# Kernel tuning notes

Hardware: AMD Instinct MI355X
Metric: run time of the kernel (lower is better)

The kernel has to match this reference:

```python
"""One layer of a hybrid autoregressive decoder trunk.

Layer (sandwich RMSNorm around every sub-layer, macaron half-step FFNs):
  x = x + 1/2 * PostNorm(SwiGLU_1(PreNorm(x)))
  x = x +       PostNorm(Mixer(PreNorm(x)))
  x = x + 1/2 * PostNorm(SwiGLU_2(PreNorm(x)))
Mixer = parallel head groups (Hymba style) behind ONE combined input projection:
  columns [0:512)     -> multi-scale causal pooling mixer (PoolFormer style), 4 channel groups,
                         trailing windows 2/4/8/16 via cumulative sums, minus the token,
                         per-group linear map, per-channel scale
  columns [512:1280)  -> sliding-window (128) GQA with per-head attention sinks (gpt-oss style),
                         8 query heads / 2 kv heads, head_dim 64, partial rotary (first 16 dims,
                         theta 500000), computed in banded 128-query blocks
  each group output is RMS-normalised, concatenated (1024 wide) and mapped by ONE output projection.
Inputs: x (BATCH, SEQ, D_MODEL) float32, positions (BATCH, SEQ) int32, per-layer weights stacked on a
leading DEPTH axis. Output: (BATCH, SEQ, D_MODEL).
"""
import jax, jax.numpy as jnp
from jax import lax

D_MODEL = 1024
BATCH = 4
SEQ = 8192
DEPTH = 1

POOL_WINDOWS = (2, 4, 8, 16)
POOL_WIDTH = D_MODEL // 2
POOL_GROUP = POOL_WIDTH // len(POOL_WINDOWS)
HEAD_DIM = 64
N_HEADS = (D_MODEL // 2) // HEAD_DIM
N_KV_HEADS = 2
ATTN_WIDTH = N_HEADS * HEAD_DIM
KV_WIDTH = N_KV_HEADS * HEAD_DIM
WINDOW = 128
BLOCK = 128
ROPE_THETA = 500000.0
ROT_DIM = HEAD_DIM // 4
MIX_WIDTH = POOL_WIDTH + ATTN_WIDTH
IN_WIDTH = POOL_WIDTH + ATTN_WIDTH + 2 * KV_WIDTH
D_FF = 2816
EPS = 1e-6
NEG_INF = -1e30


def rms_norm(x, g):
    xf = x.astype(jnp.float32)
    y = xf * lax.rsqrt(jnp.mean(xf * xf, axis=-1, keepdims=True) + EPS)
    return (y * g.astype(jnp.float32)).astype(x.dtype)


def swiglu(h, w_gu, w_down):
    gate, up = jnp.split(h @ w_gu, 2, axis=-1)
    return (jax.nn.silu(gate) * up) @ w_down


def pool_mix(u, w_pool, pool_scale):
    B, S, C = u.shape
    uf = u.astype(jnp.float32)
    cs = jnp.concatenate([jnp.zeros((B, 1, C), jnp.float32), jnp.cumsum(uf, axis=1)], axis=1)
    t = jnp.arange(S)
    outs = []
    for g, w in enumerate(POOL_WINDOWS):
        lo, hi = g * POOL_GROUP, (g + 1) * POOL_GROUP
        start = jnp.maximum(t + 1 - w, 0)
        cnt = (t + 1 - start).astype(jnp.float32)
        csg = cs[:, :, lo:hi]
        mean = (csg[:, 1:] - csg[:, start]) / cnt[None, :, None]
        outs.append(mean - uf[:, :, lo:hi])
    d = jnp.stack(outs, axis=2).astype(u.dtype)
    y = jnp.einsum('bsgc,gcd->bsgd', d, w_pool).reshape(B, S, POOL_WIDTH)
    return y * pool_scale


def apply_partial_rope(x, cos, sin):
    half = ROT_DIM // 2
    x1, x2 = x[..., :half], x[..., half:ROT_DIM]
    rot = jnp.concatenate([x1 * cos - x2 * sin, x2 * cos + x1 * sin], axis=-1)
    return jnp.concatenate([rot, x[..., ROT_DIM:]], axis=-1)


def swa_with_sinks(q, k, v, sinks):
    B, S = q.shape[0], q.shape[1]
    nb = S // BLOCK
    G = N_HEADS // N_KV_HEADS
    qb = q.reshape(B, nb, BLOCK, N_KV_HEADS, G, HEAD_DIM)
    pad = ((0, 0), (BLOCK, 0), (0, 0), (0, 0))
    kp = jnp.pad(k, pad).reshape(B, nb + 1, BLOCK, N_KV_HEADS, HEAD_DIM)
    vp = jnp.pad(v, pad).reshape(B, nb + 1, BLOCK, N_KV_HEADS, HEAD_DIM)
    kb = jnp.concatenate([kp[:, :-1], kp[:, 1:]], axis=2)
    vb = jnp.concatenate([vp[:, :-1], vp[:, 1:]], axis=2)
    s = jnp.einsum('bnqkgd,bnjkd->bnkgqj', qb, kb,
                   preferred_element_type=jnp.float32) * (HEAD_DIM ** -0.5)
    qi = jnp.arange(BLOCK)[:, None]
    kj = jnp.arange(2 * BLOCK)[None, :]
    diff = qi + BLOCK - kj
    band = (diff >= 0) & (diff < WINDOW)
    key_abs = jnp.arange(nb)[:, None] * BLOCK - BLOCK + kj
    valid = band[None] & (key_abs >= 0)[:, None, :]
    s = jnp.where(valid[None, :, None, None], s, NEG_INF)
    sink = jnp.broadcast_to(sinks.astype(jnp.float32).reshape(1, 1, N_KV_HEADS, G, 1, 1),
                            s.shape[:-1] + (1,))
    p = jax.nn.softmax(jnp.concatenate([s, sink], axis=-1), axis=-1)[..., :-1]
    o = jnp.einsum('bnkgqj,bnjkd->bnqkgd', p.astype(v.dtype), vb)
    return o.reshape(B, S, ATTN_WIDTH)


def token_mixer(h, cos, sin, w_in, w_pool, pool_scale, sinks, g_pool, g_attn, w_out):
    B, S, _ = h.shape
    z = h @ w_in
    u = z[..., :POOL_WIDTH]
    q = z[..., POOL_WIDTH:MIX_WIDTH].reshape(B, S, N_HEADS, HEAD_DIM)
    k = z[..., MIX_WIDTH:MIX_WIDTH + KV_WIDTH].reshape(B, S, N_KV_HEADS, HEAD_DIM)
    v = z[..., MIX_WIDTH + KV_WIDTH:].reshape(B, S, N_KV_HEADS, HEAD_DIM)
    pool_out = pool_mix(u, w_pool, pool_scale)
    q = apply_partial_rope(q, cos, sin)
    k = apply_partial_rope(k, cos, sin)
    attn_out = swa_with_sinks(q, k, v, sinks)
    y = jnp.concatenate([rms_norm(pool_out, g_pool), rms_norm(attn_out, g_attn)], axis=-1)
    return y @ w_out


def setup_inputs(seed: int = 0) -> dict:
    key = jax.random.key(seed)
    ks = jax.random.split(key, 24)
    f32 = jnp.float32

    def w(k, shape, fan_in):
        return jax.random.normal(k, shape, f32) * fan_in ** -0.5

    def gain(k, n):
        return 1.0 + 0.05 * jax.random.normal(k, (DEPTH, n), f32)

    x = jax.random.normal(ks[0], (BATCH, SEQ, D_MODEL), f32)
    offset = jax.random.randint(ks[1], (BATCH, 1), 0, 4096, jnp.int32)
    positions = offset + jnp.arange(SEQ, dtype=jnp.int32)[None, :]
    return {
        "x": x,
        "positions": positions,
        "ffn1_pre": gain(ks[2], D_MODEL),
        "ffn1_w_gu": w(ks[3], (DEPTH, D_MODEL, 2 * D_FF), D_MODEL),
        "ffn1_w_down": w(ks[4], (DEPTH, D_FF, D_MODEL), D_FF),
        "ffn1_post": gain(ks[5], D_MODEL),
        "mix_pre": gain(ks[6], D_MODEL),
        "w_in": w(ks[7], (DEPTH, D_MODEL, IN_WIDTH), D_MODEL),
        "w_pool": w(ks[8], (DEPTH, len(POOL_WINDOWS), POOL_GROUP, POOL_GROUP), POOL_GROUP),
        "pool_scale": 0.5 + 0.05 * jax.random.normal(ks[9], (DEPTH, POOL_WIDTH), f32),
        "sinks": 0.5 * jax.random.normal(ks[10], (DEPTH, N_HEADS), f32),
        "g_pool": gain(ks[11], POOL_WIDTH),
        "g_attn": gain(ks[12], ATTN_WIDTH),
        "w_out": w(ks[13], (DEPTH, MIX_WIDTH, D_MODEL), MIX_WIDTH),
        "mix_post": gain(ks[14], D_MODEL),
        "ffn2_pre": gain(ks[15], D_MODEL),
        "ffn2_w_gu": w(ks[16], (DEPTH, D_MODEL, 2 * D_FF), D_MODEL),
        "ffn2_w_down": w(ks[17], (DEPTH, D_FF, D_MODEL), D_FF),
        "ffn2_post": gain(ks[18], D_MODEL),
    }


def reference(x, positions, ffn1_pre, ffn1_w_gu, ffn1_w_down, ffn1_post,
              mix_pre, w_in, w_pool, pool_scale, sinks, g_pool, g_attn, w_out, mix_post,
              ffn2_pre, ffn2_w_gu, ffn2_w_down, ffn2_post):
    inv_freq = ROPE_THETA ** (-jnp.arange(0, ROT_DIM, 2, dtype=jnp.float32) / ROT_DIM)
    ang = positions.astype(jnp.float32)[..., None] * inv_freq
    cos = jnp.cos(ang)[:, :, None, :].astype(x.dtype)
    sin = jnp.sin(ang)[:, :, None, :].astype(x.dtype)
    for l in range(DEPTH):
        h = swiglu(rms_norm(x, ffn1_pre[l]), ffn1_w_gu[l], ffn1_w_down[l])
        x = x + 0.5 * rms_norm(h, ffn1_post[l])
        h = token_mixer(rms_norm(x, mix_pre[l]), cos, sin, w_in[l], w_pool[l], pool_scale[l],
                        sinks[l], g_pool[l], g_attn[l], w_out[l])
        x = x + rms_norm(h, mix_post[l])
        h = swiglu(rms_norm(x, ffn2_pre[l]), ffn2_w_gu[l], ffn2_w_down[l])
        x = x + 0.5 * rms_norm(h, ffn2_post[l])
    return x
```

## Files before the change

kernel.hip:

```cpp
#include <hip/hip_runtime.h>
#include <hip/hip_cooperative_groups.h>
#include <cstdio>
#include <cstdint>
namespace cg = cooperative_groups;
namespace pg8 {
#define PG8_LAS __attribute__((address_space(3)))
typedef unsigned short bf16_t;
typedef short bf16x8 __attribute__((ext_vector_type(8)));
typedef float f32x4 __attribute__((ext_vector_type(4)));
typedef unsigned u32x4 __attribute__((ext_vector_type(4)));
constexpr int BM = 256, BK = 64, HALF = 128, HTB = HALF * BK * 2  , STAGE_BYTES = 8 * HTB, NXCD = 8, WGM = 8;

__host__ __device__ __forceinline__ int lds_byte(int r, int c) { const int st = (r >> 4) * 2 + (c >> 5), rr = r & 15, cc = c & 31, ob = rr * 64 + cc * 2; return st * 1024 + (ob ^ (((ob >> 9) & 1) << 5)); }
__host__ __device__ __forceinline__ void stage_rc(int b, int& R, int& C) { const int st = b / 1024, sb = b % 1024, swz = sb ^ (((sb >> 9) & 1) << 5); R = (st >> 1) * 16 + swz / 64; C = (st & 1) * 32 + (swz % 64) / 2; }
__host__ __device__ __forceinline__ int perm32(int rho) { const int n = rho >> 4, i = rho & 15; return 8 * (i >> 2) + 4 * n + (i & 3); }

struct Unit { int pm, pn; };
struct Gemm { const bf16_t* A; const bf16_t* Bt; int M, N, K; };

struct StaticOrder {
    int nM, nN, nwg, G, c;
    __host__ __device__ void init(int M, int N, int G_, int c_) { nM = M / BM; nN = N / BM; nwg = nM * nN; G = G_; c = c_; }
    __host__ __device__ bool next(int i, Unit& u) const {
        const long L = (long)i * G + c; if (L >= nwg) return false;
        int wgid = (int)L; { const int q = nwg / NXCD, r = nwg % NXCD, xcd = wgid % NXCD, off = wgid / NXCD; wgid = (xcd < r ? xcd * (q + 1) : r * (q + 1) + (xcd - r) * q) + off; }
        const int nig = WGM * nN, gid = wgid / nig, fm = gid * WGM, gsz = (nM - fm) < WGM ? (nM - fm) : WGM;
        u.pm = fm + ((wgid % nig) % gsz); u.pn = (wgid % nig) / gsz; return true;
    }
    __device__ __forceinline__ void a_ready(const Unit&) const {}
    __device__ __forceinline__ void done(const Unit&) const {}
};

__device__ __forceinline__ unsigned cvt_pk_bf16(float lo, float hi) { unsigned r; asm volatile("v_cvt_pk_bf16_f32 %0, %1, %2" : "=v"(r) : "v"(lo), "v"(hi)); return r; }
typedef float f32x2 __attribute__((ext_vector_type(2)));
__device__ __forceinline__ f32x2 gelu_pk(f32x2 v) {
    const f32x2 av = __builtin_elementwise_abs(v), d = av * 0.2316418882f + 1.0f;
    f32x2 t; t.x = __builtin_amdgcn_rcpf(d.x); t.y = __builtin_amdgcn_rcpf(d.y);
    f32x2 q = t * 0.5307027145f + (-0.7265760135f); q = q * t + 0.7107068705f; q = q * t + (-0.142248368f); q = q * t + 0.127414796f; q = q * t;
    const f32x2 s = (v * v) * (-0.72134752044f);
    f32x2 e; e.x = __builtin_amdgcn_exp2f(s.x); e.y = __builtin_amdgcn_exp2f(s.y);
    const f32x2 m = v * (q * e), r = v - m;
    f32x2 o; o.x = v.x < 0.f ? m.x : r.x; o.y = v.y < 0.f ? m.y : r.y; return o;
}

template <int ACT  > struct EpiBf16 {
    static constexpr bool PERM = true, AFTER_DRAIN = false; static_assert(ACT == 0 || ACT == 1, "EpiBf16: ACT is 0 (none) or 1 (gelu_pk)");
    bf16_t* O; int ldc; const float* bias; int split_cols; size_t split_stride; float scale0;
    __device__ __forceinline__ void operator()(const f32x4 (&acc)[2][2][4][2], const Unit& u, int wr, int wc, int fr, int fq) const {
        const int row0 = u.pm * BM + wr * 64 + fr; int colt = u.pn * BM; bf16_t* base = O;
        float sc = 1.f; if (split_cols) { const int t = colt / split_cols; base += (size_t)t * split_stride; colt -= t * split_cols; if (t == 0) sc = scale0; }
        const int col0 = colt + wc * 32 + 8 * fq, bcol0 = u.pn * BM + wc * 32 + 8 * fq;
        f32x4 bv[2][2];
#pragma unroll
        for (int bj = 0; bj < 2; ++bj)
#pragma unroll
            for (int n = 0; n < 2; ++n) bv[bj][n] = bias ? *(const f32x4*)(bias + bcol0 + bj * HALF + 4 * n) : (f32x4){0.f, 0.f, 0.f, 0.f};
#pragma unroll
        for (int ai = 0; ai < 2; ++ai)
#pragma unroll
            for (int m = 0; m < 4; ++m) { bf16_t* rowp = base + (size_t)(row0 + ai * HALF + m * 16) * ldc + col0;
#pragma unroll
                for (int bj = 0; bj < 2; ++bj) { f32x4 v0 = acc[ai][bj][m][0] + bv[bj][0], v1 = acc[ai][bj][m][1] + bv[bj][1];
                    if (ACT == 1) { f32x2 a = gelu_pk((f32x2){v0[0], v0[1]}), b = gelu_pk((f32x2){v0[2], v0[3]}), c = gelu_pk((f32x2){v1[0], v1[1]}), d = gelu_pk((f32x2){v1[2], v1[3]});
                        v0 = (f32x4){a.x, a.y, b.x, b.y}; v1 = (f32x4){c.x, c.y, d.x, d.y}; }
                    v0 = v0 * sc; v1 = v1 * sc; u32x4 w; w.x = cvt_pk_bf16(v0[0], v0[1]); w.y = cvt_pk_bf16(v0[2], v0[3]); w.z = cvt_pk_bf16(v1[0], v1[1]); w.w = cvt_pk_bf16(v1[2], v1[3]);
                    *(u32x4*)(rowp + bj * HALF) = w; } }
    }
};
typedef __bf16 bf16x2_t __attribute__((ext_vector_type(2)));
__device__ __forceinline__ unsigned cvtpk(float lo, float hi) { f32x2 v = {lo, hi}; bf16x2_t b = __builtin_convertvector(v, bf16x2_t); return __builtin_bit_cast(unsigned, b); }
__device__ __forceinline__ float silu_mul(float g, float u) { const float e = __builtin_amdgcn_exp2f(-1.4426950408889634f * g); return g * __builtin_amdgcn_rcpf(1.0f + e) * u; }

struct EpiSwiGLU {
    static constexpr bool PERM = true, AFTER_DRAIN = false;
    bf16_t* O; int ldc;
    __device__ __forceinline__ void operator()(const f32x4 (&acc)[2][2][4][2], const Unit& u, int wr, int wc, int fr, int fq) const {
        const int row0 = u.pm * BM + wr * 64 + fr, col0 = u.pn * HALF + wc * 32 + 8 * fq;
#pragma unroll
        for (int ai = 0; ai < 2; ++ai)
#pragma unroll
            for (int m = 0; m < 4; ++m) { bf16_t* rowp = O + (size_t)(row0 + ai * HALF + m * 16) * ldc + col0;
                const f32x4 g0 = acc[ai][0][m][0], g1 = acc[ai][0][m][1], u0 = acc[ai][1][m][0], u1 = acc[ai][1][m][1];
                u32x4 w; w.x = cvtpk(silu_mul(g0[0], u0[0]), silu_mul(g0[1], u0[1])); w.y = cvtpk(silu_mul(g0[2], u0[2]), silu_mul(g0[3], u0[3]));
                w.z = cvtpk(silu_mul(g1[0], u1[0]), silu_mul(g1[1], u1[1])); w.w = cvtpk(silu_mul(g1[2], u1[2]), silu_mul(g1[3], u1[3]));
                *(u32x4*)rowp = w; }
    }
};
struct EpiRowScale {
    static constexpr bool PERM = true, AFTER_DRAIN = false;
    bf16_t* O; int ldc; const float* rs;
    __device__ __forceinline__ void operator()(const f32x4 (&acc)[2][2][4][2], const Unit& u, int wr, int wc, int fr, int fq) const {
        const int row0 = u.pm * BM + wr * 64 + fr, col0 = u.pn * BM + wc * 32 + 8 * fq;
#pragma unroll
        for (int ai = 0; ai < 2; ++ai)
#pragma unroll
            for (int m = 0; m < 4; ++m) { const int row = row0 + ai * HALF + m * 16; const float sc = rs[row]; bf16_t* rowp = O + (size_t)row * ldc + col0;
#pragma unroll
                for (int bj = 0; bj < 2; ++bj) { const f32x4 v0 = acc[ai][bj][m][0] * sc, v1 = acc[ai][bj][m][1] * sc;
                    u32x4 w; w.x = cvtpk(v0[0], v0[1]); w.y = cvtpk(v0[2], v0[3]); w.z = cvtpk(v1[0], v1[1]); w.w = cvtpk(v1[2], v1[3]);
                    *(u32x4*)(rowp + bj * HALF) = w; } }
    }
};
struct EpiZ {
    static constexpr bool PERM = true, AFTER_DRAIN = false;
    bf16_t* Z; bf16_t* Vt; const float* cs; float qscale; int seq;
    __device__ __forceinline__ void operator()(const f32x4 (&acc)[2][2][4][2], const Unit& u, int wr, int wc, int fr, int fq) const {
        const int row0 = u.pm * BM + wr * 64 + fr, cl = wc * 32 + 8 * fq;
#pragma unroll
        for (int bj = 0; bj < 2; ++bj) {
            const int colh = u.pn * BM + bj * HALF;
            const bool isV = (colh == 1152);
            const bool rope = (colh >= 512) && (colh < 1152) && ((wc & 1) == 0) && (fq < 2);
            const float sc = (colh >= 512 && colh < 1024) ? qscale : 1.0f;
#pragma unroll
            for (int ai = 0; ai < 2; ++ai)
#pragma unroll
                for (int m = 0; m < 4; ++m) { const int row = row0 + ai * HALF + m * 16;
                    f32x4 v0 = acc[ai][bj][m][0], v1 = acc[ai][bj][m][1];
                    if (isV) {
                        const int b = row / seq, s = row - b * seq;
#pragma unroll
                        for (int i = 0; i < 4; ++i) { const int c0 = cl + i, c1 = cl + 4 + i;
                            Vt[((size_t)((b * 2 + (c0 >> 6)) * 64 + (c0 & 63))) * seq + s] = (bf16_t)(cvtpk(v0[i], 0.f) & 0xffffu);
                            Vt[((size_t)((b * 2 + (c1 >> 6)) * 64 + (c1 & 63))) * seq + s] = (bf16_t)(cvtpk(v1[i], 0.f) & 0xffffu); }
                    } else {
                        if (rope) { const f32x4 c = *(const f32x4*)(cs + (size_t)row * 16 + 4 * fq), sn = *(const f32x4*)(cs + (size_t)row * 16 + 8 + 4 * fq);
                            const f32x4 n0 = v0 * c - v1 * sn, n1 = v1 * c + v0 * sn; v0 = n0; v1 = n1; }
                        v0 = v0 * sc; v1 = v1 * sc;
                        u32x4 w; w.x = cvtpk(v0[0], v0[1]); w.y = cvtpk(v0[2], v0[3]); w.z = cvtpk(v1[0], v1[1]); w.w = cvtpk(v1[2], v1[3]);
                        *(u32x4*)(Z + (size_t)row * 1280 + colh + cl) = w; }
                }
        }
    }
};
template <class Epi, class Sched, bool ALIGN_EPI = false, bool SP2 = false>
__device__ __forceinline__ void gemm_phase(PG8_LAS unsigned char* lds, const Gemm g, const Sched& S, const Epi& E) {
    const int tid = threadIdx.x, wid = __builtin_amdgcn_readfirstlane(tid >> 6), lane = tid & 63, wr = wid >> 2, wc = wid & 3, fr = lane & 15, fq = lane >> 4;
    const int K = g.K, nt = K / BK;
    unsigned voffA[2], voffB[2];
#pragma unroll
    for (int i = 0; i < 2; ++i) { int R, C; stage_rc(tid * 16 + i * 8192, R, C); const int Rb = Epi::PERM ? ((R & ~31) + perm32(R & 31)) : R;
        voffA[i] = (unsigned)(R * K + C) * 2u; voffB[i] = (unsigned)(Rb * K + C) * 2u; }
    const size_t kstep = (size_t)(BK * 2);
    const size_t hstep = (size_t)HALF * K * 2;
    const size_t tstep = 2 * hstep;
    const unsigned ldsw = (unsigned)wid * 1024u;
    const int aoff = lds_byte(wr * 64 + fr, fq * 8), boff = lds_byte(wc * 32 + fr, fq * 8);
#define PG8_SA(b, h) (((b) * 2 + (h)) * HTB)
#define PG8_SB(b, h) ((4 + (b) * 2 + (h)) * HTB)
#define PG8_STAGE(bufoff, gbase, voff) do { _Pragma("unroll") for (int _i = 0; _i < 2; ++_i) \
        __builtin_amdgcn_global_load_lds((const unsigned*)((const char*)(gbase) + (voff)[_i]), (PG8_LAS unsigned*)(lds + (bufoff) + ldsw + _i * 8192), 16, 0, 0); } while (0)
#define PG8_LDA(dst, b, h) do { _Pragma("unroll") for (int m = 0; m < 4; ++m) _Pragma("unroll") for (int k = 0; k < 2; ++k) dst[m][k] = *(const PG8_LAS bf16x8*)(lds + PG8_SA(b, h) + aoff + m * 2048 + k * 1024); } while (0)
#define PG8_LDB(dst, b, h) do { _Pragma("unroll") for (int n = 0; n < 2; ++n) _Pragma("unroll") for (int k = 0; k < 2; ++k) dst[n][k] = *(const PG8_LAS bf16x8*)(lds + PG8_SB(b, h) + boff + n * 2048 + k * 1024); } while (0)
#define PG8_MMA(ai, bj, At, Bt) do { __builtin_amdgcn_s_setprio(1); _Pragma("unroll") for (int m = 0; m < 4; ++m) _Pragma("unroll") for (int n = 0; n < 2; ++n) _Pragma("unroll") for (int k = 0; k < 2; ++k) \
        acc[ai][bj][m][n] = __builtin_amdgcn_mfma_f32_16x16x32_bf16(Bt[n][k], At[m][k], acc[ai][bj][m][n], 0, 0, 0); __builtin_amdgcn_s_setprio(0); } while (0)
#define PG8_WAIT_V(n) asm volatile("s_waitcnt vmcnt(" #n ")" ::: "memory")
#define PG8_WAIT_L(n) asm volatile("s_waitcnt lgkmcnt(" #n ")" ::: "memory")
#define PG8_BAR __builtin_amdgcn_s_barrier()
#define PG8_SCHED __builtin_amdgcn_sched_barrier(0)
    Unit cur, nxt; int ui = 0;
    if (!S.next(0, cur)) return;
    f32x4 acc[2][2][4][2];
#pragma unroll
    for (int a = 0; a < 2; ++a)
#pragma unroll
        for (int b = 0; b < 2; ++b)
#pragma unroll
            for (int m = 0; m < 4; ++m)
#pragma unroll
                for (int n = 0; n < 2; ++n) acc[a][b][m][n] = (f32x4){0.f, 0.f, 0.f, 0.f};
    bf16x8 At[4][2], B0[2][2], B1[2][2];
// ... 78 lines not shown
#undef PG8_BAR
#undef PG8_SCHED
}
}
constexpr int BATCH = 4, SEQ = 8192, D = 1024, M = BATCH * SEQ, FF = 2816, NGU = 2 * FF, NIN = 1280, NBLK = M / 128, NB_SEQ = SEQ / 128;
constexpr float EPS = 1e-6f;
constexpr float QSCALE = 0.125f * 1.4426950408889634f;
constexpr float LOG2E = 1.4426950408889634f;
constexpr int NWAVES = 8, NTHREADS = 512;
constexpr size_t MiB = 1u << 20;
constexpr size_t WS_WGU1 = 0, WS_WGU2 = 11 * MiB, WS_WD1 = 22 * MiB, WS_WD2 = 28 * MiB, WS_WIN = 34 * MiB, WS_WOUT = 37 * MiB, WS_WPOOL = 39 * MiB, WS_CS = 40 * MiB;
constexpr size_t WS_CTL = 46 * MiB, CTL_BYTES = 16384, WS_RA = 47 * MiB;
constexpr size_t WS_A = 48 * MiB, WS_HD = 112 * MiB, WS_H = 176 * MiB, WS_Z = 176 * MiB, WS_VT = 256 * MiB, WS_Y = 264 * MiB, WS_XR = 352 * MiB, WS_END = 416 * MiB;
static_assert((size_t)NGU * D * 2 <= 11 * MiB && (size_t)D * FF * 2 <= 6 * MiB && (size_t)NIN * D * 2 <= 3 * MiB && (size_t)M * 16 * 4 <= 8 * MiB, "ws map");
static_assert(WS_Z + (size_t)M * NIN * 2 <= WS_VT && WS_VT + (size_t)M * 128 * 2 <= WS_Y && WS_Y + (size_t)M * D * 2 <= WS_END && WS_H + (size_t)M * FF * 2 <= WS_XR && WS_XR + (size_t)M * D * 2 <= WS_END, "ws map 2");
constexpr int LDS_BYTES = 163840;
constexpr int KL_OFF = 0, KL_PITCH = 144, VL_OFF = 36864, VL_PITCH = 520, UL_OFF = 70144, UL_PITCH = 272, UL_ROWS = 143, DL_OFF = UL_OFF + 38912, DL_PITCH = 272;
constexpr int RAL_OFF = DL_OFF + 34816, ASTG_OFF = RAL_OFF + 512, MISC_OFF = ASTG_OFF + 16384;
static_assert(UL_ROWS * UL_PITCH <= 38912 && MISC_OFF >= 131072 && MISC_OFF + 128 <= LDS_BYTES && ASTG_OFF % 16 == 0 && DL_OFF % 16 == 0, "LDS map");

#define LAS __attribute__((address_space(3)))
typedef unsigned short bf16;
typedef unsigned u32x4 __attribute__((ext_vector_type(4)));
typedef unsigned u32x2 __attribute__((ext_vector_type(2)));
typedef float f32x4 __attribute__((ext_vector_type(4)));
typedef float f32x16 __attribute__((ext_vector_type(16)));
typedef short bf16x8 __attribute__((ext_vector_type(8)));
using pg8::cvtpk;
__device__ __forceinline__ float bflo(unsigned w) { return __uint_as_float(w << 16); }
__device__ __forceinline__ float bfhi(unsigned w) { return __uint_as_float(w & 0xffff0000u); }
__device__ __forceinline__ float wave_sum(float v) {
#pragma unroll
    for (int o = 1; o < 64; o <<= 1) v += __shfl_xor(v, o);
    return v;
}
__device__ __forceinline__ float half_sum32(float v) {
#pragma unroll
    for (int o = 1; o < 32; o <<= 1) v += __shfl_xor(v, o);
    return v;
}
__device__ __forceinline__ int crow(int r, int hi) { return (r & 3) + 8 * (r >> 2) + 4 * hi; }

struct Args {
    const float* x; const int* pos;
    const float *ffn1_pre, *ffn1_wgu, *ffn1_wd, *ffn1_post, *mix_pre, *w_in, *w_pool, *pool_scale, *sinks, *g_pool, *g_attn, *w_out, *mix_post, *ffn2_pre, *ffn2_wgu, *ffn2_wd, *ffn2_post;
    float* out; unsigned char* ws; int ph_lo, ph_hi;
};

__device__ __forceinline__ int dest_row(int mode, int n) {
    if (mode == 1) { return n < FF ? ((n >> 7) * 256 + (n & 127)) : ((((n - FF) >> 7) * 256) + 128 + ((n - FF) & 127)); }
    if (mode == 2) { if (n >= 512 && n < 1152) { const int d = n & 63; const int p = (d >= 4 && d < 8) ? d + 4 : ((d >= 8 && d < 12) ? d - 4 : d); return (n - d) + p; } return n; }
    return n;
}
__device__ __forceinline__ void transpose_item(const float* W, int K, int N, bf16* WT, int mode, LAS float* scr, int item, int lane) {
    const int nblk = N / 32, kb = item / nblk, nb = item % nblk, k0 = 64 * kb, n0 = 32 * nb;
#pragma unroll 8
    for (int i = 0; i < 32; ++i) { const int kk = 2 * i + (lane >> 5); scr[kk * 33 + (lane & 31)] = W[(size_t)(k0 + kk) * N + n0 + (lane & 31)]; }
    asm volatile("s_waitcnt lgkmcnt(0)" ::: "memory");
    const int c = lane & 7;
#pragma unroll
    for (int j = 0; j < 4; ++j) { const int n = (lane >> 3) + 8 * j; const LAS float* s = scr + (8 * c) * 33 + n;
        u32x4 o; o.x = cvtpk(s[0 * 33], s[1 * 33]); o.y = cvtpk(s[2 * 33], s[3 * 33]); o.z = cvtpk(s[4 * 33], s[5 * 33]); o.w = cvtpk(s[6 * 33], s[7 * 33]);
        *(u32x4*)(WT + (size_t)dest_row(mode, n0 + n) * K + k0 + 8 * c) = o; }
    asm volatile("s_waitcnt lgkmcnt(0)" ::: "memory");
}
__device__ __forceinline__ void sincos_f(float a, float& sn, float& cn) {
    const double ad = (double)a; const double q = __builtin_rint(ad * 0.63661977236758134308);
    const float r = (float)__builtin_fma(-q, 1.57079632679489661923, ad); const int qi = ((int)q) & 3;
    const float z = r * r;
    const float s = r + r * z * (-1.6666654611e-1f + z * (8.3321608736e-3f + z * (-1.9515295891e-4f)));
    const float c = 1.0f - 0.5f * z + z * z * (4.166664568298827e-2f + z * (-1.388731625493765e-3f + z * 2.443315711809948e-5f));
    sn = (qi == 0) ? s : (qi == 1) ? c : (qi == 2) ? -s : -c;
    cn = (qi == 0) ? c : (qi == 1) ? -s : (qi == 2) ? -c : s;
}
__device__ __forceinline__ float inv_freq(int i) {
    return i == 0 ? 1.0f : i == 1 ? 0.19392274474868576f : i == 2 ? 0.03760603093086393f : i == 3 ? 0.007292664737217109f : i == 4 ? 0.001414213562373095f : i == 5 ? 0.0002742481756762073f : i == 6 ? 5.318295896944988e-05f : 1.031338537721246e-05f;
}
__device__ __forceinline__ void prenorm_rows(const float* x, const float* g, bf16* a, int gw, int NGW, int lane) {
    f32x4 gv[4];
#pragma unroll
    for (int j = 0; j < 4; ++j) gv[j] = *((const f32x4*)g + lane + 64 * j);
    for (int m = gw; m < M; m += NGW) {
        const f32x4* xr = (const f32x4*)(x + (size_t)m * D) + lane; f32x4 v[4]; float s = 0.f;
#pragma unroll
        for (int j = 0; j < 4; ++j) { v[j] = xr[64 * j]; s += (v[j].x * v[j].x + v[j].y * v[j].y) + (v[j].z * v[j].z + v[j].w * v[j].w); }
        const float r = 1.0f / sqrtf(wave_sum(s) * (1.0f / D) + EPS);
        u32x2* o = (u32x2*)(a + (size_t)m * D) + lane;
#pragma unroll
        for (int j = 0; j < 4; ++j) { const f32x4 y = v[j] * r * gv[j]; u32x2 w; w.x = cvtpk(y.x, y.y); w.y = cvtpk(y.z, y.w); o[64 * j] = w; }
    }
}
template <bool HAS_A, bool XI_BF, bool XO_BF>
__device__ __forceinline__ void thin_rows(const void* xi, void* xo, const bf16* h, const float* gpost, const float* gpre, bf16* a, float coef, int gw, int NGW, int lane) {
    for (int m = gw; m < M; m += NGW) {
        const u32x2* hr = (const u32x2*)(h + (size_t)m * D) + lane;
        f32x4 v[4], hv[4]; float s = 0.f;
#pragma unroll
        for (int j = 0; j < 4; ++j) {
            if (XI_BF) { const u32x2 w = ((const u32x2*)((const bf16*)xi + (size_t)m * D) + lane)[64 * j]; v[j] = (f32x4){bflo(w.x), bfhi(w.x), bflo(w.y), bfhi(w.y)}; }
            else v[j] = ((const f32x4*)((const float*)xi + (size_t)m * D) + lane)[64 * j];
            const u32x2 w = hr[64 * j]; hv[j] = (f32x4){bflo(w.x), bfhi(w.x), bflo(w.y), bfhi(w.y)};
            s += (hv[j].x * hv[j].x + hv[j].y * hv[j].y) + (hv[j].z * hv[j].z + hv[j].w * hv[j].w); }
        const float r1 = coef / sqrtf(wave_sum(s) * (1.0f / D) + EPS);
        float s2 = 0.f;
#pragma unroll
        for (int j = 0; j < 4; ++j) { const f32x4 gp = *((const f32x4*)gpost + lane + 64 * j); v[j] = v[j] + hv[j] * r1 * gp;
            s2 += (v[j].x * v[j].x + v[j].y * v[j].y) + (v[j].z * v[j].z + v[j].w * v[j].w); }
#pragma unroll
        for (int j = 0; j < 4; ++j) {
            if (XO_BF) { u32x2 w; w.x = cvtpk(v[j].x, v[j].y); w.y = cvtpk(v[j].z, v[j].w); ((u32x2*)((bf16*)xo + (size_t)m * D) + lane)[64 * j] = w; }
            else ((f32x4*)((float*)xo + (size_t)m * D) + lane)[64 * j] = v[j]; }
        if (HAS_A) {
            const float r2 = 1.0f / sqrtf(wave_sum(s2) * (1.0f / D) + EPS);
            u32x2* o = (u32x2*)(a + (size_t)m * D) + lane;
#pragma unroll
            for (int j = 0; j < 4; ++j) { const f32x4 gq = *((const f32x4*)gpre + lane + 64 * j); const f32x4 y = v[j] * r2 * gq; u32x2 w; w.x = cvtpk(y.x, y.y); w.y = cvtpk(y.z, y.w); o[64 * j] = w; }
        }
    }
}
#define XB_TMO      128
#define XB_XCNT(j)  (256  + 64 * (j))
#define XB_XSUB(j)  (1280 + 64 * (j))
#define XB_XGEN(j)  (2304 + 64 * (j))
#define XB_TOP      3328
#define XB_TOPGEN   3392
#define XCD_BAR_WORDS 3456
#define XB_SPIN_CAP (1u << 18)

__device__ __forceinline__ unsigned xb_ld(unsigned* p)              { return __hip_atomic_load(p, __ATOMIC_RELAXED, __HIP_MEMORY_SCOPE_AGENT); }
__device__ __forceinline__ unsigned xb_add(unsigned* p, unsigned v) { return __hip_atomic_fetch_add(p, v, __ATOMIC_RELAXED, __HIP_MEMORY_SCOPE_AGENT); }
__device__ __forceinline__ unsigned xb_xcc_id() { return (unsigned)__builtin_amdgcn_s_getreg((3 << 11) | 20) & 0xFu; }
#define XB_SPIN(cond, bar) do { unsigned _sp = 0; while (cond) { __builtin_amdgcn_s_sleep(1); \
    if ((++_sp & 255u) == 0u) { if (xb_ld(&(bar)[XB_TMO])) break; if (_sp > XB_SPIN_CAP) { atomicAdd(&(bar)[XB_TMO], 1u); break; } } } } while (0)

struct XcdBarrier {
    unsigned* bar; unsigned x;
    volatile LAS unsigned* st;
};

__device__ __forceinline__ XcdBarrier xcd_barrier_post(unsigned* bar, volatile LAS unsigned* st) {
    XcdBarrier b; b.bar = bar; b.x = xb_xcc_id(); b.st = st;
    if (threadIdx.x == 0) (void)xb_add(&bar[XB_XCNT(b.x)], 1u);
    return b;
}
__device__ __forceinline__ void xcd_barrier_complete(unsigned* bar, unsigned x, unsigned& nloc, unsigned& nx) {
    const unsigned G = gridDim.x * gridDim.y * gridDim.z;
    unsigned sum, cnt, mine, sp = 0u;
    for (;;) {
        sum = 0u; cnt = 0u; mine = 0u;
#pragma unroll
        for (unsigned j = 0; j < 16; ++j) { const unsigned c = xb_ld(&bar[XB_XCNT(j)]); sum += c; cnt += (c > 0u) ? 1u : 0u; mine = (j == x) ? c : mine; }
        if (sum == G) break;
        __builtin_amdgcn_s_sleep(1);
        if ((++sp & 255u) == 0u) { if (xb_ld(&bar[XB_TMO])) break; if (sp > XB_SPIN_CAP) { atomicAdd(&bar[XB_TMO], 1u); break; } }
    }
    nloc = mine > 0u ? mine : 1u; nx = cnt > 0u ? cnt : 1u;
}

__device__ __forceinline__ void xcd_barrier(const XcdBarrier& b) {
    asm volatile("s_waitcnt vmcnt(0)" ::: "memory");
    __syncthreads();
    if (threadIdx.x == 0) {
        unsigned* bar = b.bar;
        __builtin_amdgcn_s_waitcnt(0);
        unsigned nloc = b.st[0], nx = b.st[1];
        if (nloc == 0u) { xcd_barrier_complete(bar, b.x, nloc, nx); b.st[0] = nloc; b.st[1] = nx; }
        const unsigned old = xb_add(&bar[XB_XSUB(b.x)], 1u);
        const unsigned gen = old / nloc;
        if (old + 1u == (gen + 1u) * nloc) {
            __builtin_amdgcn_fence(__ATOMIC_RELEASE, "agent");
// ... 185 lines not shown
#pragma unroll
    for (int d0 = 0; d0 < 4; ++d0) qr[d0] = *(const bf16x8*)(qp + 16 * d0);
#pragma unroll
    for (int k = 0; k < 8; ++k) {
        const int i = htid + 256 * k, key = i >> 3, cc = i & 7; const bool valid = (n > 0) || (key >= 128);
        u32x4 v = (u32x4){0u, 0u, 0u, 0u};
        if (valid) v = *(const u32x4*)(c.Z + (c.rowbase + key - 128) * NIN + 1024 + KH * 64 + cc * 8);
        *(LAS u32x4*)(lds + KL_OFF + key * KL_PITCH + cc * 16) = v;
    }
#pragma unroll
    for (int k = 0; k < 8; ++k) {
        const int i = htid + 256 * k, d = i >> 5, cc = i & 31; const bool valid = (n > 0) || (cc >= 16);
        u32x4 v = (u32x4){0u, 0u, 0u, 0u};
        if (valid) v = *(const u32x4*)(c.Vt + ((size_t)((c.b * 2 + KH) * 64 + d)) * SEQ + n * 128 - 128 + cc * 8);
        LAS u32x2* dst = (LAS u32x2*)(lds + VL_OFF + d * VL_PITCH + cc * 16);
        dst[0] = (u32x2){v.x, v.y}; dst[1] = (u32x2){v.z, v.w};
    }
    __syncthreads();
    att_item<KH, 0>(c, qr, qp, ssacc); __syncthreads();
    att_item<KH, 1>(c, qr, qp, ssacc); __syncthreads();
    att_item<KH, 2>(c, qr, qp, ssacc); __syncthreads();
    att_item<KH, 3>(c, qr, qp, ssacc);
}
__device__ __forceinline__ void att_half(const MixCtx& c) {
    f32x16 ssacc;
#pragma unroll
    for (int r = 0; r < 16; ++r) ssacc[r] = 0.f;
    att_kvhead<0>(c, ssacc); __syncthreads();
    att_kvhead<1>(c, ssacc);
    { int lane = c.lane; OPAQUE_V(lane); const int r32 = lane & 31, hi = lane >> 5; LAS float* RAL = (LAS float*)(c.lds + RAL_OFF);
#pragma unroll
      for (int r = 0; r < 16; ++r) { const int ro = (r & 3) + 8 * (r >> 2) + 4 * hi; const float ss = half_sum32(ssacc[r]);
          if (r32 == 0) RAL[32 * c.hw + ro] = __builtin_amdgcn_rsqf(ss * (1.0f / 512.0f) + EPS); } }
    __syncthreads(); __syncthreads(); __syncthreads(); __syncthreads();
}
__device__ __forceinline__ void mixer_block(LAS unsigned char* lds, int blk, const bf16* Z, const bf16* Vt, const bf16* WpT, const float* pool_scale, const float* sinks,
                                            const float* g_pool, const float* g_attn, bf16* Y, float* RA, int tid, int wid, int lane) {
    OPAQUE_V(tid); OPAQUE_V(lane); OPAQUE_S(wid);
    MixCtx c; c.lds = lds; c.Z = Z; c.Vt = Vt; c.WpT = WpT; c.pool_scale = pool_scale; c.sinks = sinks; c.g_pool = g_pool; c.g_attn = g_attn; c.Y = Y; c.RA = RA; c.rowbase = (size_t)blk * 128;
    c.b = blk / NB_SEQ; c.n = blk % NB_SEQ; c.htid = tid & 255; c.lane = lane; c.hw = wid & 3;
    if (wid < 4) pool_half(c); else att_half(c);
}
__global__ void __launch_bounds__(NTHREADS, 2) hybrid_fwd(Args args) {
    extern __shared__ __attribute__((aligned(16))) unsigned char lds_raw[];
    LAS unsigned char* lds = (LAS unsigned char*)lds_raw;
    cg::grid_group grid = cg::this_grid();
    const int tid = threadIdx.x, lane = tid & 63, wid = __builtin_amdgcn_readfirstlane(tid >> 6);
    const int G = gridDim.x, bx = blockIdx.x;
    const int vcu = (G % 8 == 0) ? (bx % 8) * (G / 8) + bx / 8 : bx;
    const int gw = vcu * NWAVES + wid, NGW = G * NWAVES;
    unsigned char* ws = args.ws;
    bf16 *Wgu1 = (bf16*)(ws + WS_WGU1), *Wgu2 = (bf16*)(ws + WS_WGU2), *Wd1 = (bf16*)(ws + WS_WD1), *Wd2 = (bf16*)(ws + WS_WD2), *Win = (bf16*)(ws + WS_WIN), *Wout = (bf16*)(ws + WS_WOUT), *WpT = (bf16*)(ws + WS_WPOOL);
    float* CS = (float*)(ws + WS_CS);
    bf16 *A = (bf16*)(ws + WS_A), *HD = (bf16*)(ws + WS_HD), *H = (bf16*)(ws + WS_H), *Z = (bf16*)(ws + WS_Z), *Vt = (bf16*)(ws + WS_VT), *Y = (bf16*)(ws + WS_Y), *XR = (bf16*)(ws + WS_XR); float* RAg = (float*)(ws + WS_RA);
    const int lo = args.ph_lo, hi = args.ph_hi;
#define IN(k) (lo <= (k) && (k) < hi)
#define SEAM(k) do { if (IN(k) && IN((k) + 1)) { if ((k) == 0) grid.sync(); else xcd_barrier(bar); } } while (0)
    if (tid < 32) ((LAS unsigned*)(lds + MISC_OFF))[tid] = 0u;
    __syncthreads();
    XcdBarrier bar; bar.bar = (unsigned*)(ws + WS_CTL); bar.x = 0; bar.st = nullptr;
    if (hi - lo > 1) bar = xcd_barrier_post((unsigned*)(ws + WS_CTL), (volatile LAS unsigned*)(lds + MISC_OFF) + 8);

    if (IN(0)) {
        LAS float* scr = (LAS float*)(lds + wid * 16384);
        constexpr int I_GU = (D / 64) * (NGU / 32), I_DN = (FF / 64) * (D / 32), I_IN = (D / 64) * (NIN / 32), I_OUT = (D / 64) * (D / 32), I_PL = 4 * 2 * 4;
        constexpr int NITEMS = 2 * I_GU + 2 * I_DN + I_IN + I_OUT + I_PL;
        for (int it = gw; it < NITEMS; it += NGW) {
            int r = it;
            if (r < I_GU) { transpose_item(args.ffn1_wgu, D, NGU, Wgu1, 1, scr, r, lane); continue; } r -= I_GU;
            if (r < I_GU) { transpose_item(args.ffn2_wgu, D, NGU, Wgu2, 1, scr, r, lane); continue; } r -= I_GU;
            if (r < I_DN) { transpose_item(args.ffn1_wd, FF, D, Wd1, 0, scr, r, lane); continue; } r -= I_DN;
            if (r < I_DN) { transpose_item(args.ffn2_wd, FF, D, Wd2, 0, scr, r, lane); continue; } r -= I_DN;
            if (r < I_IN) { transpose_item(args.w_in, D, NIN, Win, 2, scr, r, lane); continue; } r -= I_IN;
            if (r < I_OUT) { transpose_item(args.w_out, D, D, Wout, 0, scr, r, lane); continue; } r -= I_OUT;
            { const int g = r >> 3; transpose_item(args.w_pool + (size_t)g * 16384, 128, 128, WpT + (size_t)g * 16384, 0, scr, r & 7, lane); }
        }
        for (int idx = vcu * NTHREADS + tid; idx < M * 8; idx += G * NTHREADS) {
            const int row = idx >> 3, i = idx & 7; const float ang = (float)args.pos[row] * inv_freq(i);
            float sn, cn; sincos_f(ang, sn, cn); CS[(size_t)row * 16 + i] = cn; CS[(size_t)row * 16 + 8 + i] = sn;
        }
        prenorm_rows(args.x, args.ffn1_pre, A, gw, NGW, lane);
    }
    SEAM(0);
    if (IN(1)) {
        pg8::Gemm g{A, Wgu1, M, NGU, D}; pg8::StaticOrder S; S.init(M, NGU, G, bx); pg8::EpiSwiGLU E{H, FF};
        pg8::gemm_phase<pg8::EpiSwiGLU, pg8::StaticOrder, true, true>(lds, g, S, E);
    }
    SEAM(1);
    if (IN(2)) {
        pg8::Gemm g{H, Wd1, M, D, FF}; pg8::StaticOrder S; S.init(M, D, G, bx); pg8::EpiBf16<0> E{HD, D, nullptr, 0, 0, 1.f};
        pg8::gemm_phase<pg8::EpiBf16<0>, pg8::StaticOrder, true, true>(lds, g, S, E);
    }
    SEAM(2);
    if (IN(3)) thin_rows<true, false, true>(args.x, XR, HD, args.ffn1_post, args.mix_pre, A, 0.5f, gw, NGW, lane);
    SEAM(3);
    if (IN(4)) {
        pg8::Gemm g{A, Win, M, NIN, D}; pg8::StaticOrder S; S.init(M, NIN, G, bx); pg8::EpiZ E{Z, Vt, CS, QSCALE, SEQ};
        pg8::gemm_phase<pg8::EpiZ, pg8::StaticOrder, true, true>(lds, g, S, E);
    }
    SEAM(4);
    if (IN(5)) { for (int blk = vcu; blk < NBLK; blk += G) mixer_block(lds, blk, Z, Vt, WpT, args.pool_scale, args.sinks, args.g_pool, args.g_attn, Y, RAg, tid, wid, lane); }
    SEAM(5);
    if (IN(6)) {
        pg8::Gemm g{Y, Wout, M, D, D}; pg8::StaticOrder S; S.init(M, D, G, bx); pg8::EpiRowScale E{HD, D, RAg};
        pg8::gemm_phase<pg8::EpiRowScale, pg8::StaticOrder, true, true>(lds, g, S, E);
    }
    SEAM(6);
    if (IN(7)) thin_rows<true, true, true>(XR, XR, HD, args.mix_post, args.ffn2_pre, A, 1.0f, gw, NGW, lane);
    SEAM(7);
    if (IN(8)) {
        pg8::Gemm g{A, Wgu2, M, NGU, D}; pg8::StaticOrder S; S.init(M, NGU, G, bx); pg8::EpiSwiGLU E{H, FF};
        pg8::gemm_phase<pg8::EpiSwiGLU, pg8::StaticOrder, true, true>(lds, g, S, E);
    }
    SEAM(8);
    if (IN(9)) {
        pg8::Gemm g{H, Wd2, M, D, FF}; pg8::StaticOrder S; S.init(M, D, G, bx); pg8::EpiBf16<0> E{HD, D, nullptr, 0, 0, 1.f};
        pg8::gemm_phase<pg8::EpiBf16<0>, pg8::StaticOrder, true, true>(lds, g, S, E);
    }
    SEAM(9);
    if (IN(10)) thin_rows<false, true, false>(XR, args.out, HD, args.ffn2_post, nullptr, nullptr, 0.5f, gw, NGW, lane);
#undef IN
#undef SEAM
}

#ifndef MK_N_LAUNCHES
#define MK_N_LAUNCHES 1
#endif
extern "C" void kernel_launch(void* const* d_in, const int* in_sizes, int n_in, void* d_out, int out_size, void* d_ws, size_t ws_size, hipStream_t stream) {
    static int grid = 0;
    if (grid == 0) {
        if (n_in != 19 || in_sizes[0] != M * D || out_size != M * D || ws_size < WS_END) { fprintf(stderr, "kernel_launch: unexpected shapes (n_in %d, in0 %d, out %d, ws %zu)\n", n_in, n_in > 0 ? in_sizes[0] : -1, out_size, ws_size); grid = -1; return; }
        int dev = 0, cus = 0, per_cu = 0;
        if (hipGetDevice(&dev) != hipSuccess || hipDeviceGetAttribute(&cus, hipDeviceAttributeMultiprocessorCount, dev) != hipSuccess) { grid = -1; return; }
        if (hipFuncSetAttribute((const void*)hybrid_fwd, hipFuncAttributeMaxDynamicSharedMemorySize, LDS_BYTES) != hipSuccess) { fprintf(stderr, "kernel_launch: hipFuncSetAttribute failed\n"); grid = -1; return; }
        if (hipOccupancyMaxActiveBlocksPerMultiprocessor(&per_cu, (const void*)hybrid_fwd, NTHREADS, LDS_BYTES) != hipSuccess || per_cu < 1) { fprintf(stderr, "kernel_launch: occupancy query says %d\n", per_cu); per_cu = 1; }
        (void)hipGetLastError();
        grid = cus * 1;
    }
    if (grid < 0) return;
    if (hipMemsetAsync((char*)d_ws + WS_CTL, 0, CTL_BYTES, stream) != hipSuccess) { fprintf(stderr, "kernel_launch: memset failed\n"); return; }
    Args a{};
    a.x = (const float*)d_in[0]; a.pos = (const int*)d_in[1];
    a.ffn1_pre = (const float*)d_in[2]; a.ffn1_wgu = (const float*)d_in[3]; a.ffn1_wd = (const float*)d_in[4]; a.ffn1_post = (const float*)d_in[5];
    a.mix_pre = (const float*)d_in[6]; a.w_in = (const float*)d_in[7]; a.w_pool = (const float*)d_in[8]; a.pool_scale = (const float*)d_in[9]; a.sinks = (const float*)d_in[10];
    a.g_pool = (const float*)d_in[11]; a.g_attn = (const float*)d_in[12]; a.w_out = (const float*)d_in[13]; a.mix_post = (const float*)d_in[14];
    a.ffn2_pre = (const float*)d_in[15]; a.ffn2_wgu = (const float*)d_in[16]; a.ffn2_wd = (const float*)d_in[17]; a.ffn2_post = (const float*)d_in[18];
    a.out = (float*)d_out; a.ws = (unsigned char*)d_ws;
    constexpr int NPH = 11;
#if MK_N_LAUNCHES == 1
    a.ph_lo = 0; a.ph_hi = NPH;
    { void* kargs[] = {&a}; hipError_t e = hipLaunchCooperativeKernel((const void*)hybrid_fwd, dim3(grid), dim3(NTHREADS), kargs, LDS_BYTES, stream);
      if (e != hipSuccess) fprintf(stderr, "kernel_launch: cooperative launch failed: %s (grid %d)\n", hipGetErrorString(e), grid); }
#else
    for (int p = 0; p < NPH; ++p) { a.ph_lo = p; a.ph_hi = p + 1; void* kargs[] = {&a};
        hipError_t e = hipLaunchCooperativeKernel((const void*)hybrid_fwd, dim3(grid), dim3(NTHREADS), kargs, LDS_BYTES, stream);
        if (e != hipSuccess) { fprintf(stderr, "kernel_launch: launch %d failed: %s\n", p, hipGetErrorString(e)); break; } }
#endif
}
```

Measured before the change: 1.399 ms.

## Fold pre-norm gains into weights and apply row rsqrt in GEMM epilogues

The pre-norm RMSNorm gains are multiplied into the weight matrices during the transpose/convert pass. The thin row kernels now store only a per-row rsqrt scale, and that scale is applied to the accumulators in the SwiGLU and input-projection epilogues. This removes a separate normalized activation buffer A and its extra writes: the GEMMs read the bf16 residual stream XR directly. The cost is a per-row scale load in each epilogue, plus a small numerical change because bf16 rounding now happens before normalisation.

```diff
diff --git a/kernel.hip b/kernel.hip
--- a/kernel.hip
+++ b/kernel.hip
@@ -73,14 +73,14 @@
 
 struct EpiSwiGLU {
     static constexpr bool PERM = true, AFTER_DRAIN = false;
-    bf16_t* O; int ldc;
+    bf16_t* O; int ldc; const float* rs;
     __device__ __forceinline__ void operator()(const f32x4 (&acc)[2][2][4][2], const Unit& u, int wr, int wc, int fr, int fq) const {
         const int row0 = u.pm * BM + wr * 64 + fr, col0 = u.pn * HALF + wc * 32 + 8 * fq;
 #pragma unroll
         for (int ai = 0; ai < 2; ++ai)
 #pragma unroll
-            for (int m = 0; m < 4; ++m) { bf16_t* rowp = O + (size_t)(row0 + ai * HALF + m * 16) * ldc + col0;
-                const f32x4 g0 = acc[ai][0][m][0], g1 = acc[ai][0][m][1], u0 = acc[ai][1][m][0], u1 = acc[ai][1][m][1];
+            for (int m = 0; m < 4; ++m) { const int row = row0 + ai * HALF + m * 16; bf16_t* rowp = O + (size_t)row * ldc + col0; const float r = rs[row];
+                const f32x4 g0 = acc[ai][0][m][0] * r, g1 = acc[ai][0][m][1] * r, u0 = acc[ai][1][m][0] * r, u1 = acc[ai][1][m][1] * r;
                 u32x4 w; w.x = cvtpk(silu_mul(g0[0], u0[0]), silu_mul(g0[1], u0[1])); w.y = cvtpk(silu_mul(g0[2], u0[2]), silu_mul(g0[3], u0[3]));
                 w.z = cvtpk(silu_mul(g1[0], u1[0]), silu_mul(g1[1], u1[1])); w.w = cvtpk(silu_mul(g1[2], u1[2]), silu_mul(g1[3], u1[3]));
                 *(u32x4*)rowp = w; }
@@ -103,7 +103,7 @@
 };
 struct EpiZ {
     static constexpr bool PERM = true, AFTER_DRAIN = false;
-    bf16_t* Z; bf16_t* Vt; const float* cs; float qscale; int seq;
+    bf16_t* Z; bf16_t* Vt; const float* cs; float qscale; int seq; const float* rs;
     __device__ __forceinline__ void operator()(const f32x4 (&acc)[2][2][4][2], const Unit& u, int wr, int wc, int fr, int fq) const {
         const int row0 = u.pm * BM + wr * 64 + fr, cl = wc * 32 + 8 * fq;
 #pragma unroll
@@ -116,7 +116,8 @@
             for (int ai = 0; ai < 2; ++ai)
 #pragma unroll
                 for (int m = 0; m < 4; ++m) { const int row = row0 + ai * HALF + m * 16;
-                    f32x4 v0 = acc[ai][bj][m][0], v1 = acc[ai][bj][m][1];
+                    const float r = rs[row];
+                    f32x4 v0 = acc[ai][bj][m][0] * r, v1 = acc[ai][bj][m][1] * r;
                     if (isV) {
                         const int b = row / seq, s = row - b * seq;
 #pragma unroll
@@ -301,10 +302,10 @@
     if (mode == 2) { if (n >= 512 && n < 1152) { const int d = n & 63; const int p = (d >= 4 && d < 8) ? d + 4 : ((d >= 8 && d < 12) ? d - 4 : d); return (n - d) + p; } return n; }
     return n;
 }
-__device__ __forceinline__ void transpose_item(const float* W, int K, int N, bf16* WT, int mode, LAS float* scr, int item, int lane) {
+__device__ __forceinline__ void transpose_item(const float* W, int K, int N, bf16* WT, int mode, LAS float* scr, int item, int lane, const float* gk = nullptr) {
     const int nblk = N / 32, kb = item / nblk, nb = item % nblk, k0 = 64 * kb, n0 = 32 * nb;
 #pragma unroll 8
-    for (int i = 0; i < 32; ++i) { const int kk = 2 * i + (lane >> 5); scr[kk * 33 + (lane & 31)] = W[(size_t)(k0 + kk) * N + n0 + (lane & 31)]; }
+    for (int i = 0; i < 32; ++i) { const int kk = 2 * i + (lane >> 5); const float gg = gk ? gk[k0 + kk] : 1.0f; scr[kk * 33 + (lane & 31)] = W[(size_t)(k0 + kk) * N + n0 + (lane & 31)] * gg; }
     asm volatile("s_waitcnt lgkmcnt(0)" ::: "memory");
     const int c = lane & 7;
 #pragma unroll
@@ -325,22 +326,20 @@
 __device__ __forceinline__ float inv_freq(int i) {
     return i == 0 ? 1.0f : i == 1 ? 0.19392274474868576f : i == 2 ? 0.03760603093086393f : i == 3 ? 0.007292664737217109f : i == 4 ? 0.001414213562373095f : i == 5 ? 0.0002742481756762073f : i == 6 ? 5.318295896944988e-05f : 1.031338537721246e-05f;
 }
-__device__ __forceinline__ void prenorm_rows(const float* x, const float* g, bf16* a, int gw, int NGW, int lane) {
-    f32x4 gv[4];
-#pragma unroll
-    for (int j = 0; j < 4; ++j) gv[j] = *((const f32x4*)g + lane + 64 * j);
+__device__ __forceinline__ void prenorm_rows(const float* x, bf16* xb, float* rs, int gw, int NGW, int lane) {
     for (int m = gw; m < M; m += NGW) {
         const f32x4* xr = (const f32x4*)(x + (size_t)m * D) + lane; f32x4 v[4]; float s = 0.f;
 #pragma unroll
         for (int j = 0; j < 4; ++j) { v[j] = xr[64 * j]; s += (v[j].x * v[j].x + v[j].y * v[j].y) + (v[j].z * v[j].z + v[j].w * v[j].w); }
+        u32x2* o = (u32x2*)(xb + (size_t)m * D) + lane;
+#pragma unroll
+        for (int j = 0; j < 4; ++j) { u32x2 w; w.x = cvtpk(v[j].x, v[j].y); w.y = cvtpk(v[j].z, v[j].w); o[64 * j] = w; }
         const float r = 1.0f / sqrtf(wave_sum(s) * (1.0f / D) + EPS);
-        u32x2* o = (u32x2*)(a + (size_t)m * D) + lane;
-#pragma unroll
-        for (int j = 0; j < 4; ++j) { const f32x4 y = v[j] * r * gv[j]; u32x2 w; w.x = cvtpk(y.x, y.y); w.y = cvtpk(y.z, y.w); o[64 * j] = w; }
+        if (lane == 0) rs[m] = r;
     }
 }
 template <bool HAS_A, bool XI_BF, bool XO_BF>
-__device__ __forceinline__ void thin_rows(const void* xi, void* xo, const bf16* h, const float* gpost, const float* gpre, bf16* a, float coef, int gw, int NGW, int lane) {
+__device__ __forceinline__ void thin_rows(const void* xi, void* xo, const bf16* h, const float* gpost, float* rsout, float coef, int gw, int NGW, int lane) {
     for (int m = gw; m < M; m += NGW) {
         const u32x2* hr = (const u32x2*)(h + (size_t)m * D) + lane;
         f32x4 v[4], hv[4]; float s = 0.f;
@@ -359,12 +358,7 @@
         for (int j = 0; j < 4; ++j) {
             if (XO_BF) { u32x2 w; w.x = cvtpk(v[j].x, v[j].y); w.y = cvtpk(v[j].z, v[j].w); ((u32x2*)((bf16*)xo + (size_t)m * D) + lane)[64 * j] = w; }
             else ((f32x4*)((float*)xo + (size_t)m * D) + lane)[64 * j] = v[j]; }
-        if (HAS_A) {
-            const float r2 = 1.0f / sqrtf(wave_sum(s2) * (1.0f / D) + EPS);
-            u32x2* o = (u32x2*)(a + (size_t)m * D) + lane;
-#pragma unroll
-            for (int j = 0; j < 4; ++j) { const f32x4 gq = *((const f32x4*)gpre + lane + 64 * j); const f32x4 y = v[j] * r2 * gq; u32x2 w; w.x = cvtpk(y.x, y.y); w.y = cvtpk(y.z, y.w); o[64 * j] = w; }
-        }
+        if (HAS_A) { const float r2 = 1.0f / sqrtf(wave_sum(s2) * (1.0f / D) + EPS); if (lane == 0) rsout[m] = r2; }
     }
 }
 #define XB_TMO      128
@@ -656,7 +650,7 @@
     unsigned char* ws = args.ws;
     bf16 *Wgu1 = (bf16*)(ws + WS_WGU1), *Wgu2 = (bf16*)(ws + WS_WGU2), *Wd1 = (bf16*)(ws + WS_WD1), *Wd2 = (bf16*)(ws + WS_WD2), *Win = (bf16*)(ws + WS_WIN), *Wout = (bf16*)(ws + WS_WOUT), *WpT = (bf16*)(ws + WS_WPOOL);
     float* CS = (float*)(ws + WS_CS);
-    bf16 *A = (bf16*)(ws + WS_A), *HD = (bf16*)(ws + WS_HD), *H = (bf16*)(ws + WS_H), *Z = (bf16*)(ws + WS_Z), *Vt = (bf16*)(ws + WS_VT), *Y = (bf16*)(ws + WS_Y), *XR = (bf16*)(ws + WS_XR); float* RAg = (float*)(ws + WS_RA);
+    bf16 *HD = (bf16*)(ws + WS_HD), *H = (bf16*)(ws + WS_H), *Z = (bf16*)(ws + WS_Z), *Vt = (bf16*)(ws + WS_VT), *Y = (bf16*)(ws + WS_Y), *XR = (bf16*)(ws + WS_XR); float* RAg = (float*)(ws + WS_RA); float* RS = (float*)(ws + WS_RA + 512 * 1024);
     const int lo = args.ph_lo, hi = args.ph_hi;
 #define IN(k) (lo <= (k) && (k) < hi)
 #define SEAM(k) do { if (IN(k) && IN((k) + 1)) { if ((k) == 0) grid.sync(); else xcd_barrier(bar); } } while (0)
@@ -671,11 +665,11 @@
         constexpr int NITEMS = 2 * I_GU + 2 * I_DN + I_IN + I_OUT + I_PL;
         for (int it = gw; it < NITEMS; it += NGW) {
             int r = it;
-            if (r < I_GU) { transpose_item(args.ffn1_wgu, D, NGU, Wgu1, 1, scr, r, lane); continue; } r -= I_GU;
-            if (r < I_GU) { transpose_item(args.ffn2_wgu, D, NGU, Wgu2, 1, scr, r, lane); continue; } r -= I_GU;
+            if (r < I_GU) { transpose_item(args.ffn1_wgu, D, NGU, Wgu1, 1, scr, r, lane, args.ffn1_pre); continue; } r -= I_GU;
+            if (r < I_GU) { transpose_item(args.ffn2_wgu, D, NGU, Wgu2, 1, scr, r, lane, args.ffn2_pre); continue; } r -= I_GU;
             if (r < I_DN) { transpose_item(args.ffn1_wd, FF, D, Wd1, 0, scr, r, lane); continue; } r -= I_DN;
             if (r < I_DN) { transpose_item(args.ffn2_wd, FF, D, Wd2, 0, scr, r, lane); continue; } r -= I_DN;
-            if (r < I_IN) { transpose_item(args.w_in, D, NIN, Win, 2, scr, r, lane); continue; } r -= I_IN;
+            if (r < I_IN) { transpose_item(args.w_in, D, NIN, Win, 2, scr, r, lane, args.mix_pre); continue; } r -= I_IN;
             if (r < I_OUT) { transpose_item(args.w_out, D, D, Wout, 0, scr, r, lane); continue; } r -= I_OUT;
             { const int g = r >> 3; transpose_item(args.w_pool + (size_t)g * 16384, 128, 128, WpT + (size_t)g * 16384, 0, scr, r & 7, lane); }
         }
@@ -683,11 +677,11 @@
             const int row = idx >> 3, i = idx & 7; const float ang = (float)args.pos[row] * inv_freq(i);
             float sn, cn; sincos_f(ang, sn, cn); CS[(size_t)row * 16 + i] = cn; CS[(size_t)row * 16 + 8 + i] = sn;
         }
-        prenorm_rows(args.x, args.ffn1_pre, A, gw, NGW, lane);
+        prenorm_rows(args.x, XR, RS, gw, NGW, lane);
     }
     SEAM(0);
     if (IN(1)) {
-        pg8::Gemm g{A, Wgu1, M, NGU, D}; pg8::StaticOrder S; S.init(M, NGU, G, bx); pg8::EpiSwiGLU E{H, FF};
+        pg8::Gemm g{XR, Wgu1, M, NGU, D}; pg8::StaticOrder S; S.init(M, NGU, G, bx); pg8::EpiSwiGLU E{H, FF, RS};
         pg8::gemm_phase<pg8::EpiSwiGLU, pg8::StaticOrder, true, true>(lds, g, S, E);
     }
     SEAM(1);
@@ -696,10 +690,10 @@
         pg8::gemm_phase<pg8::EpiBf16<0>, pg8::StaticOrder, true, true>(lds, g, S, E);
     }
     SEAM(2);
-    if (IN(3)) thin_rows<true, false, true>(args.x, XR, HD, args.ffn1_post, args.mix_pre, A, 0.5f, gw, NGW, lane);
+    if (IN(3)) thin_rows<true, false, true>(args.x, XR, HD, args.ffn1_post, RS, 0.5f, gw, NGW, lane);
     SEAM(3);
     if (IN(4)) {
-        pg8::Gemm g{A, Win, M, NIN, D}; pg8::StaticOrder S; S.init(M, NIN, G, bx); pg8::EpiZ E{Z, Vt, CS, QSCALE, SEQ};
+        pg8::Gemm g{XR, Win, M, NIN, D}; pg8::StaticOrder S; S.init(M, NIN, G, bx); pg8::EpiZ E{Z, Vt, CS, QSCALE, SEQ, RS};
         pg8::gemm_phase<pg8::EpiZ, pg8::StaticOrder, true, true>(lds, g, S, E);
     }
     SEAM(4);
@@ -710,10 +704,10 @@
         pg8::gemm_phase<pg8::EpiRowScale, pg8::StaticOrder, true, true>(lds, g, S, E);
     }
     SEAM(6);
-    if (IN(7)) thin_rows<true, true, true>(XR, XR, HD, args.mix_post, args.ffn2_pre, A, 1.0f, gw, NGW, lane);
+    if (IN(7)) thin_rows<true, true, true>(XR, XR, HD, args.mix_post, RS, 1.0f, gw, NGW, lane);
     SEAM(7);
     if (IN(8)) {
-        pg8::Gemm g{A, Wgu2, M, NGU, D}; pg8::StaticOrder S; S.init(M, NGU, G, bx); pg8::EpiSwiGLU E{H, FF};
+        pg8::Gemm g{XR, Wgu2, M, NGU, D}; pg8::StaticOrder S; S.init(M, NGU, G, bx); pg8::EpiSwiGLU E{H, FF, RS};
         pg8::gemm_phase<pg8::EpiSwiGLU, pg8::StaticOrder, true, true>(lds, g, S, E);
     }
     SEAM(8);
@@ -722,7 +716,7 @@
         pg8::gemm_phase<pg8::EpiBf16<0>, pg8::StaticOrder, true, true>(lds, g, S, E);
     }
     SEAM(9);
-    if (IN(10)) thin_rows<false, true, false>(XR, args.out, HD, args.ffn2_post, nullptr, nullptr, 0.5f, gw, NGW, lane);
+    if (IN(10)) thin_rows<false, true, false>(XR, args.out, HD, args.ffn2_post, nullptr, 0.5f, gw, NGW, lane);
 #undef IN
 #undef SEAM
 }
```

Measured after the change: 1.391 ms. No clear change (-0.6%).
